# Performance work log

Measured on AMD Instinct MI355X. Metric: run time of the kernel, lower is better.

Reference implementation:

```python
import math
import jax
import jax.numpy as jnp
from jax import lax
import numpy as np

D_MODEL = 1024
BATCH = 2
SEQ = 8192
DEPTH = 4

GRID_W = 64
CTX_LEN = 256
N_MOD = 9
N_NORMS = 6
D_FF = 2816
MACARON_W = 0.5
NORM_EPS = 1e-6
NEG_INF = -1e30

HY_CH = 256
HY_ORDER = 2
HY_EMB = 33
HY_FILT = 64
HY_SHORT = 3
HY_TARGET = 1e-2
HY_FAST = 0.3
HY_SLOW = 1.5

RW_HEADS = 6
RW_HD = 64
RW_W = RW_HEADS * RW_HD
RW_DECAY_LORA = 64
RW_AAA_LORA = 64
RW_GATE_LORA = 128
RW_GN_EPS = 64e-5
ROPE_BASE = 10000.0

NA_HEADS = 6
NA_HD = 64
NA_W = NA_HEADS * NA_HD
WIN_ROWS = 8
WIN_COLS = 16
COL_BLOCK = 16
COL_BAND = 32

MIX_W = HY_CH + RW_W + NA_W
HY_IN = (HY_ORDER + 1) * HY_CH
RW_IN = 3 * RW_W + 2 * RW_DECAY_LORA + 2 * RW_AAA_LORA + RW_GATE_LORA
NA_IN = 3 * NA_W
IN_W = HY_IN + RW_IN + NA_IN


def rmsnorm(x, g):
    xf = x.astype(jnp.float32)
    y = xf * lax.rsqrt(jnp.mean(xf * xf, axis=-1, keepdims=True) + NORM_EPS)
    return (y * g.astype(jnp.float32)).astype(x.dtype)


def modulate(x, shift, scale):
    return x * (1 + scale) + shift


def swiglu(u, w_gu, w_dn):
    gate, up = jnp.split(u @ w_gu, 2, axis=-1)
    return (jax.nn.silu(gate) * up) @ w_dn


def ffn_sublayer(h, shift, scale, gate, g_pre, g_post, w_gu, w_dn):
    u = modulate(rmsnorm(h, g_pre), shift, scale)
    return h + MACARON_W * gate * rmsnorm(swiglu(u, w_gu, w_dn), g_post)


def centred_depthwise_conv(x, w, b):
    k = w.shape[0]
    half = k // 2
    L = x.shape[1]
    xp = jnp.pad(x, ((0, 0), (half, half), (0, 0)))
    return sum(xp[:, j:j + L] * w[j] for j in range(k)) + b


def neighbour_tokens(x):
    xp = jnp.pad(x, ((0, 0), (1, 1), (0, 0)))
    return xp[:, :-2], xp[:, 2:]


def axial_rope_tables(L, hd):
    nf = hd // 4
    t = jnp.arange(L)
    row = (t // GRID_W).astype(jnp.float32)
    col = (t % GRID_W).astype(jnp.float32)
    inv = ROPE_BASE ** (-jnp.arange(nf, dtype=jnp.float32) / nf)
    ang_r = row[:, None] * inv
    ang_c = col[:, None] * inv
    ang = jnp.concatenate([ang_r, ang_r, ang_c, ang_c], axis=-1)
    return jnp.cos(ang), jnp.sin(ang)


def apply_rope(x, cos, sin):
    sh = x.shape
    L, hd = cos.shape
    xa = x.reshape(sh[:-1] + (2, 2, hd // 4))
    rot = jnp.stack([-xa[..., 1, :], xa[..., 0, :]], axis=-2).reshape(sh)
    bshape = (1, L) + (1,) * (x.ndim - 3) + (hd,)
    return (x * cos.reshape(bshape) + rot * sin.reshape(bshape)).astype(x.dtype)


def hyena_filters(L, w1, b1, w2, b2, w3, freq):
    f32 = jnp.float32
    t = jnp.linspace(0.0, 1.0, L, dtype=f32)[:, None]
    bands = (HY_EMB - 1) // 2
    ang = 2.0 * math.pi * jnp.arange(L, dtype=f32)[:, None] / L
    fr = jnp.linspace(1e-4, bands - 1, bands, dtype=f32)[None, :]
    z = jnp.concatenate([t, jnp.cos(fr * ang), -jnp.sin(fr * ang)], axis=-1)
    fq = freq.astype(f32)
    h = jnp.sin(fq * (z @ w1.astype(f32) + b1.astype(f32)))
    h = jnp.sin(fq * (h @ w2.astype(f32) + b2.astype(f32)))
    h = (h @ w3.astype(f32)).reshape(L, HY_ORDER, 2, HY_CH)
    deltas = jnp.abs(jnp.linspace(math.log(HY_TARGET) / HY_SLOW, math.log(HY_TARGET) / HY_FAST, HY_CH, dtype=f32))
    return h * jnp.exp(-t * deltas)[:, None, None, :]


def bidir_long_conv(u, h_fwd, h_bwd, bias):
    L = u.shape[1]
    n = 2 * L
    k = jnp.concatenate([h_fwd, jnp.zeros_like(h_fwd[:1]), h_bwd[:0:-1]], axis=0)
    uf = u.astype(jnp.float32)
    y = jnp.fft.irfft(jnp.fft.rfft(uf, n=n, axis=1) * jnp.fft.rfft(k, n=n, axis=0)[None], n=n, axis=1)[:, :L]
    return (y + uf * bias.astype(jnp.float32)).astype(u.dtype)


def hyena_mixer(p, conv_w, conv_b, filters, bias):
    v, *gates = jnp.split(centred_depthwise_conv(p, conv_w, conv_b), HY_ORDER + 1, axis=-1)
    z = v
    for o, gate in enumerate(gates):
        z = gate * bidir_long_conv(z, filters[:, o, 0], filters[:, o, 1], bias[o])
    return z


def l2_normalize(x):
    xf = x.astype(jnp.float32)
    n = jnp.sqrt(jnp.sum(xf * xf, axis=-1, keepdims=True))
    return (xf / jnp.maximum(n, 1e-12)).astype(x.dtype)


def rwkv_inputs(p, mu, w0, w2, a0, a2, g2, k_k, k_a, rope_cs):
    B, L, _ = p.shape
    prev, nxt = neighbour_tokens(p)
    xs = p + mu[0] * (prev - p) + mu[1] * (nxt - p)
    i1 = 3 * RW_W + 2 * RW_DECAY_LORA
    r, k, v, wd, ad, gd = jnp.split(xs, [RW_W, 2 * RW_W, 3 * RW_W, i1, i1 + 2 * RW_AAA_LORA], axis=-1)
    heads = lambda t: t.reshape(t.shape[:-1] + (RW_HEADS, RW_HD))
    g = jax.nn.sigmoid(gd) @ g2
    wd = jnp.tanh(wd.reshape(B, L, 2, RW_DECAY_LORA))
    logw = -jax.nn.softplus(-(w0 + jnp.einsum('bldr,drc->bldc', wd, w2))) - 0.5
    decay = jnp.exp(-jnp.exp(logw.astype(jnp.float32)))
    a = jax.nn.sigmoid(a0 + jnp.einsum('bldr,drc->bldc', ad.reshape(B, L, 2, RW_AAA_LORA), a2))
    kk = l2_normalize(heads(k * k_k))
    k_dir = heads(k[:, :, None] * (1 + (a - 1) * k_a))
    b = kk[:, :, None] * heads(a)
    r, v = heads(r), heads(v)
    r_s, kk_s, k_s, b_s = r, kk, k_dir, b
    if rope_cs is not None:
        r_s, kk_s, k_s, b_s = (apply_rope(t, rope_cs[0], rope_cs[1]) for t in (r, kk, k_dir, b))
    return (r_s, heads(decay), k_s, v, -kk_s, b_s), (r, k_dir, v, g)


def wkv7_scan(state0, scan_in, d, reverse, emit):
    r, decay, k, v, a, b = scan_in
    seq = tuple(jnp.moveaxis(t.astype(jnp.float32), 1, 0) for t in (r, decay[:, :, d], k[:, :, d], v, a, b[:, :, d]))

    def step(S, inp):
        r_t, w_t, k_t, v_t, a_t, b_t = inp
        sa = jnp.einsum('bhij,bhj->bhi', S, a_t)
        S = S * w_t[:, :, None, :] + sa[..., None] * b_t[:, :, None, :] + v_t[..., None] * k_t[:, :, None, :]
        return S, (jnp.einsum('bhij,bhj->bhi', S, r_t) if emit else None)

    S, ys = lax.scan(step, state0, seq, reverse=reverse)
    return S, (jnp.moveaxis(ys, 0, 1) if emit else None)


def rwkv_output(y_f, y_b, out_in, r_k, ln_w, ln_b):
    r, k_dir, v, g = out_in
    B, L = y_f.shape[:2]
    y = y_f + y_b
    mean = jnp.mean(y, axis=-1, keepdims=True)
    var = jnp.mean(jnp.square(y - mean), axis=-1, keepdims=True)
    y = ((y - mean) * lax.rsqrt(var + RW_GN_EPS)).reshape(B, L, RW_W) * ln_w + ln_b
    bonus = jnp.sum(r[:, :, None] * k_dir * r_k, axis=(2, 4))[..., None] * v
    return (y.astype(g.dtype) + bonus.reshape(B, L, RW_W)) * g


def natten_column_tables():
    ncb = GRID_W // COL_BLOCK
    qcols = np.arange(GRID_W).reshape(ncb, COL_BLOCK)
    win0 = np.clip(qcols - WIN_COLS // 2, 0, GRID_W - WIN_COLS)
    band0 = np.clip(np.arange(ncb) * COL_BLOCK - WIN_COLS // 2, 0, GRID_W - COL_BAND)
    band_cols = band0[:, None] + np.arange(COL_BAND)
    kc = band_cols[:, None, :]
    valid = (kc >= win0[..., None]) & (kc < win0[..., None] + WIN_COLS)
    col_off = np.clip(kc - qcols[..., None] + WIN_COLS - 1, 0, 2 * WIN_COLS - 2)
    return band_cols, valid, col_off


def natten_latent(q, k, v, k_ctx, v_ctx, rpb):
    B, L = q.shape[:2]
    rows = L // GRID_W
    kr = min(WIN_ROWS, rows)
    ncb = GRID_W // COL_BLOCK
    band_cols, valid, col_off = natten_column_tables()
    valid = jnp.asarray(valid)
    grid = lambda t: t.reshape(B, rows, GRID_W, NA_HEADS, NA_HD)
    qg, kg, vg = grid(q), grid(k), grid(v)
    scale = NA_HD ** -0.5
    n_loc = kr * COL_BAND

    def row_block(i):
        start = jnp.clip(i - WIN_ROWS // 2, 0, rows - kr)
        q_i = lax.dynamic_index_in_dim(qg, i, axis=1, keepdims=False).reshape(B, ncb, COL_BLOCK, NA_HEADS, NA_HD)
        k_i = jnp.take(lax.dynamic_slice_in_dim(kg, start, kr, axis=1), band_cols, axis=2)
        v_i = jnp.take(lax.dynamic_slice_in_dim(vg, start, kr, axis=1), band_cols, axis=2)
        row_off = start + jnp.arange(kr) - i + WIN_ROWS - 1
        bias = jnp.transpose(rpb[:, row_off][:, :, col_off], (0, 2, 3, 1, 4))
        s_loc = jnp.einsum('bnqhd,brnkhd->bhnqrk', q_i, k_i).astype(jnp.float32) * scale + bias.astype(jnp.float32)
        s_loc = jnp.where(valid[:, :, None, :], s_loc, NEG_INF)
        s_ctx = jnp.einsum('bnqhd,bchd->bhnqc', q_i, k_ctx).astype(jnp.float32) * scale
        s = jnp.concatenate([s_loc.reshape(B, NA_HEADS, ncb, COL_BLOCK, n_loc), s_ctx], axis=-1)
        p = jax.nn.softmax(s, axis=-1).astype(v.dtype)
        p_loc = p[..., :n_loc].reshape(B, NA_HEADS, ncb, COL_BLOCK, kr, COL_BAND)
        o = jnp.einsum('bhnqrk,brnkhd->bnqhd', p_loc, v_i) + jnp.einsum('bhnqc,bchd->bnqhd', p[..., n_loc:], v_ctx)
        return o.reshape(B, GRID_W, NA_W)

    out = lax.map(row_block, jnp.arange(rows))
    return jnp.moveaxis(out, 0, 1).reshape(B, L, NA_W)


def context_attention(q, k, v):
    B, Lc = q.shape[:2]
    s = jnp.einsum('bqhd,bkhd->bhqk', q, k).astype(jnp.float32) * NA_HD ** -0.5
    p = jax.nn.softmax(s, axis=-1).astype(v.dtype)
    return jnp.einsum('bhqk,bkhd->bqhd', p, v).reshape(B, Lc, NA_W)


# ... rest of the reference not shown
```

## Files before the change

### kernel.hip

```cpp
#include <hip/hip_runtime.h>
#include <hip/hip_cooperative_groups.h>
#include <cstdio>
namespace cg = cooperative_groups;
__device__ __forceinline__ int otid() { int t = threadIdx.x; asm volatile("" : "+v"(t)); return t; }
namespace pg8 {
#define PG8_LAS __attribute__((address_space(3)))
typedef unsigned short bf16_t;
typedef short bf16x8 __attribute__((ext_vector_type(8)));
typedef float f32x4 __attribute__((ext_vector_type(4)));
typedef unsigned u32x4 __attribute__((ext_vector_type(4)));
constexpr int BM = 256, BK = 64, HALF = 128, HTB = HALF * BK * 2  , STAGE_BYTES = 8 * HTB, NXCD = 8, WGM = 8;

__host__ __device__ __forceinline__ int lds_byte(int r, int c) { const int st = (r >> 4) * 2 + (c >> 5), rr = r & 15, cc = c & 31, ob = rr * 64 + cc * 2; return st * 1024 + (ob ^ (((ob >> 9) & 1) << 5)); }
__host__ __device__ __forceinline__ void stage_rc(int b, int& R, int& C) { const int st = b / 1024, sb = b % 1024, swz = sb ^ (((sb >> 9) & 1) << 5); R = (st >> 1) * 16 + swz / 64; C = (st & 1) * 32 + (swz % 64) / 2; }
__host__ __device__ __forceinline__ int perm32(int rho) { const int n = rho >> 4, i = rho & 15; return 8 * (i >> 2) + 4 * n + (i & 3); }

struct Unit { int pm, pn; };
struct Gemm { const bf16_t* A; const bf16_t* Bt; int M, N, K; };
struct StaticOrder {
    int nM, nN, nwg, G, c;
    __host__ __device__ void init(int M, int N, int G_, int c_) { nM = M / BM; nN = N / BM; nwg = nM * nN; G = G_; c = c_; }
    __host__ __device__ bool next(int i, Unit& u) const {
        const long L = (long)i * G + c; if (L >= nwg) return false;
        int wgid = (int)L; { const int q = nwg / NXCD, r = nwg % NXCD, xcd = wgid % NXCD, off = wgid / NXCD; wgid = (xcd < r ? xcd * (q + 1) : r * (q + 1) + (xcd - r) * q) + off; }
// ... 346 lines not shown
#pragma unroll
              for (int i = 0; i < 64; ++i) c += __shfl(h1, i) * w2f[i * 64 + lane];
              hl[lane * 32 + p] = sinf(fq * c); }
          __syncthreads();
          float acc0[32], acc1[32];
#pragma unroll
          for (int p = 0; p < 32; ++p) { acc0[p] = 0.f; acc1[p] = 0.f; }
#pragma unroll 2
          for (int i = 0; i < 64; ++i) { const float wa = w3[(size_t)i * 1024 + tid], wb = w3[(size_t)i * 1024 + 512 + tid];
#pragma unroll
              for (int p4 = 0; p4 < 8; ++p4) { const f32x4 hv = *(const LAS f32x4*)(hl + i * 32 + p4 * 4);
                  acc0[p4 * 4 + 0] += hv.x * wa; acc0[p4 * 4 + 1] += hv.y * wa; acc0[p4 * 4 + 2] += hv.z * wa; acc0[p4 * 4 + 3] += hv.w * wa;
                  acc1[p4 * 4 + 0] += hv.x * wb; acc1[p4 * 4 + 1] += hv.y * wb; acc1[p4 * 4 + 2] += hv.z * wb; acc1[p4 * 4 + 3] += hv.w * wb; } }
          const float dl = hy_delta(tid & 255), sc = task < 256 ? (1.0f / NFFT) : 1.0f, invL = 1.0f / (float)(L - 1);
          bf16_t* dst = task < 256 ? (bf16_t*)(ws + WS_FILT) + (size_t)tid * SEQ + n0 : (bf16_t*)(ws + WS_FILTC) + (size_t)tid * CTX + n0;
          const size_t cstep = task < 256 ? (size_t)512 * SEQ : (size_t)512 * CTX;
#pragma unroll
          for (int p8 = 0; p8 < 4; ++p8) { float d[8];
#pragma unroll
              for (int k = 0; k < 8; ++k) d[k] = __expf(-((float)(n0 + p8 * 8 + k) * invL) * dl) * sc;
              u32x4 w; w.x = cvt_pk_bf16(acc0[p8 * 8 + 0] * d[0], acc0[p8 * 8 + 1] * d[1]); w.y = cvt_pk_bf16(acc0[p8 * 8 + 2] * d[2], acc0[p8 * 8 + 3] * d[3]);
              w.z = cvt_pk_bf16(acc0[p8 * 8 + 4] * d[4], acc0[p8 * 8 + 5] * d[5]); w.w = cvt_pk_bf16(acc0[p8 * 8 + 6] * d[6], acc0[p8 * 8 + 7] * d[7]);
              *(u32x4*)(dst + p8 * 8) = w;
              w.x = cvt_pk_bf16(acc1[p8 * 8 + 0] * d[0], acc1[p8 * 8 + 1] * d[1]); w.y = cvt_pk_bf16(acc1[p8 * 8 + 2] * d[2], acc1[p8 * 8 + 3] * d[3]);
              w.z = cvt_pk_bf16(acc1[p8 * 8 + 4] * d[4], acc1[p8 * 8 + 5] * d[5]); w.w = cvt_pk_bf16(acc1[p8 * 8 + 6] * d[6], acc1[p8 * 8 + 7] * d[7]);
              *(u32x4*)(dst + cstep + p8 * 8) = w; }
      }
      __syncthreads(); }
}

__device__ __forceinline__ void ph_rowpass(const Params& P, int mode, int lpost, int gate_i, int gpost_i, float ps, int lpre, int gpre_i, int shift_i, int scale_i) {
    const int tid = otid(), lane = tid & 63, gw = blockIdx.x * NWAVE + (tid >> 6), nw = gridDim.x * NWAVE;
    const float* modv = (const float*)(P.ws + WS_MODV);
    float* H = (float*)(P.ws + WS_H); const float* Y = (const float*)(P.ws + WS_Y); bf16_t* U = (bf16_t*)(P.ws + WS_U);
    int cur_s = -1;
    float4 A[4], Bv[4], Cv[4];
#pragma unroll
    for (int j = 0; j < 4; ++j) { A[j] = make_float4(0.f, 0.f, 0.f, 0.f); Bv[j] = A[j]; Cv[j] = A[j]; }
    for (int row = gw; row < T; row += nw) {
        const int s = row < SEQ ? 0 : (row < TL ? 1 : 2);
        if (s != cur_s) { cur_s = s;
#pragma unroll
            for (int j = 0; j < 4; ++j) { const int e = lane * 4 + 256 * j;
                if (mode != 0) { const float4 g = *(const float4*)(modv + ((size_t)lpost * 3 + s) * NMOD + gate_i * D + e); const float4 gp = *(const float4*)(P.in[I_NORMG] + ((size_t)lpost * 6 + gpost_i) * D + e);
                    A[j] = make_float4(ps * g.x * gp.x, ps * g.y * gp.y, ps * g.z * gp.z, ps * g.w * gp.w); }
                if (mode != 2) { const float4 sc = *(const float4*)(modv + ((size_t)lpre * 3 + s) * NMOD + scale_i * D + e); const float4 gq = *(const float4*)(P.in[I_NORMG] + ((size_t)lpre * 6 + gpre_i) * D + e);
                    Bv[j] = make_float4(gq.x * (1.f + sc.x), gq.y * (1.f + sc.y), gq.z * (1.f + sc.z), gq.w * (1.f + sc.w));
                    Cv[j] = *(const float4*)(modv + ((size_t)lpre * 3 + s) * NMOD + shift_i * D + e); } } }
        float4 h[4];
        if (mode == 0) { const float* src = row < TL ? P.in[I_X] + (size_t)row * D : P.in[I_CTX] + (size_t)(row - TL) * D;
#pragma unroll
            for (int j = 0; j < 4; ++j) h[j] = *(const float4*)(src + lane * 4 + 256 * j);
        } else {
            float4 y[4]; float ss = 0.f;
#pragma unroll
            for (int j = 0; j < 4; ++j) { h[j] = *(const float4*)(H + (size_t)row * D + lane * 4 + 256 * j); y[j] = *(const float4*)(Y + (size_t)row * D + lane * 4 + 256 * j);
                ss += y[j].x * y[j].x + y[j].y * y[j].y + y[j].z * y[j].z + y[j].w * y[j].w; }
            ss = wsum(ss); const float r = rsqrtf(ss * (1.0f / D) + NORM_EPS);
#pragma unroll
            for (int j = 0; j < 4; ++j) { h[j].x += A[j].x * (y[j].x * r); h[j].y += A[j].y * (y[j].y * r); h[j].z += A[j].z * (y[j].z * r); h[j].w += A[j].w * (y[j].w * r); }
        }
        if (mode == 2) { if (row < TL) {
#pragma unroll
                for (int j = 0; j < 4; ++j) *(float4*)(P.out + (size_t)row * D + lane * 4 + 256 * j) = h[j]; }
            continue; }
        float s2 = 0.f;
#pragma unroll
        for (int j = 0; j < 4; ++j) { *(float4*)(H + (size_t)row * D + lane * 4 + 256 * j) = h[j]; s2 += h[j].x * h[j].x + h[j].y * h[j].y + h[j].z * h[j].z + h[j].w * h[j].w; }
        s2 = wsum(s2); const float r2 = rsqrtf(s2 * (1.0f / D) + NORM_EPS);
#pragma unroll
        for (int j = 0; j < 4; ++j) { u32x2 w; w.x = cvt_pk_bf16(h[j].x * r2 * Bv[j].x + Cv[j].x, h[j].y * r2 * Bv[j].y + Cv[j].y); w.y = cvt_pk_bf16(h[j].z * r2 * Bv[j].z + Cv[j].z, h[j].w * r2 * Bv[j].w + Cv[j].w);
            *(u32x2*)(U + (size_t)row * D + lane * 4 + 256 * j) = w; }
    }
}

struct EpiGU {
    static constexpr bool PERM = true, AFTER_DRAIN = false;
    bf16_t* O;
    __device__ __forceinline__ void operator()(const f32x4 (&acc)[2][2][4][2], const pg8::Unit& u, int wr, int wc, int fr, int fq) const {
        const int row0 = u.pm * 256 + wr * 64 + fr, col0 = u.pn * 128 + wc * 32 + 8 * fq;
#pragma unroll
        for (int ai = 0; ai < 2; ++ai)
#pragma unroll
            for (int m = 0; m < 4; ++m) { float o[8];
#pragma unroll
                for (int n = 0; n < 2; ++n)
#pragma unroll
                    for (int j = 0; j < 4; ++j) { const float g = acc[ai][0][m][n][j], up = acc[ai][1][m][n][j]; o[n * 4 + j] = g * __builtin_amdgcn_rcpf(1.0f + __expf(-g)) * up; }
                u32x4 w; w.x = cvt_pk_bf16(o[0], o[1]); w.y = cvt_pk_bf16(o[2], o[3]); w.z = cvt_pk_bf16(o[4], o[5]); w.w = cvt_pk_bf16(o[6], o[7]);
                *(u32x4*)(O + (size_t)(row0 + ai * 128 + m * 16) * DFF + col0) = w; }
    }
};
struct EpiF32 {
    static constexpr bool PERM = false, AFTER_DRAIN = false;
    float* C;
    __device__ __forceinline__ void operator()(const f32x4 (&acc)[2][2][4][2], const pg8::Unit& u, int wr, int wc, int fr, int fq) const {
        const int row0 = u.pm * 256 + wr * 64 + fr, col0 = u.pn * 256 + wc * 32 + 4 * fq;
#pragma unroll
        for (int ai = 0; ai < 2; ++ai)
#pragma unroll
            for (int m = 0; m < 4; ++m) { float* rowp = C + (size_t)(row0 + ai * 128 + m * 16) * D + col0;
#pragma unroll
                for (int bj = 0; bj < 2; ++bj)
#pragma unroll
                    for (int n = 0; n < 2; ++n) *(f32x4*)(rowp + bj * 128 + n * 16) = acc[ai][bj][m][n]; }
    }
};
struct EpiWin {
    static constexpr bool PERM = true, AFTER_DRAIN = false;
    bf16_t* PHYT; bf16_t* PRW; bf16_t* PNA;
    __device__ __forceinline__ void operator()(const f32x4 (&acc)[2][2][4][2], const pg8::Unit& u, int wr, int wc, int fr, int fq) const {
        const int row0 = u.pm * 256 + wr * 64 + fr;
        if (u.pn < 3) {
#pragma unroll
            for (int bj = 0; bj < 2; ++bj) { bf16_t* cp = PHYT + (size_t)(u.pn * 256 + bj * 128 + wc * 32 + 8 * fq) * T + row0;
#pragma unroll
                for (int ai = 0; ai < 2; ++ai)
#pragma unroll
                    for (int m = 0; m < 4; ++m) { const f32x4 v0 = acc[ai][bj][m][0], v1 = acc[ai][bj][m][1]; bf16_t* rp = cp + ai * 128 + m * 16;
                        const unsigned w0 = cvt_pk_bf16(v0[0], v0[1]), w1 = cvt_pk_bf16(v0[2], v0[3]), w2 = cvt_pk_bf16(v1[0], v1[1]), w3 = cvt_pk_bf16(v1[2], v1[3]);
                        rp[0] = (bf16_t)w0; rp[(size_t)T] = (bf16_t)(w0 >> 16); rp[(size_t)2 * T] = (bf16_t)w1; rp[(size_t)3 * T] = (bf16_t)(w1 >> 16);
                        rp[(size_t)4 * T] = (bf16_t)w2; rp[(size_t)5 * T] = (bf16_t)(w2 >> 16); rp[(size_t)6 * T] = (bf16_t)w3; rp[(size_t)7 * T] = (bf16_t)(w3 >> 16); } }
            return; }
        bf16_t* base; int ld, cbase;
        if (u.pn < 9) { base = PRW; ld = RW_IN; cbase = u.pn * 256 - HY_IN; }
        else { base = PNA; ld = NA_IN; cbase = u.pn * 256 - HY_IN - RW_IN; }
        const int nbj = (u.pn == 13) ? 1 : 2;
#pragma unroll
        for (int ai = 0; ai < 2; ++ai)
#pragma unroll
            for (int m = 0; m < 4; ++m)
#pragma unroll
                for (int bj = 0; bj < 2; ++bj) { if (bj < nbj) { const f32x4 v0 = acc[ai][bj][m][0], v1 = acc[ai][bj][m][1];
                    u32x4 w; w.x = cvt_pk_bf16(v0[0], v0[1]); w.y = cvt_pk_bf16(v0[2], v0[3]); w.z = cvt_pk_bf16(v1[0], v1[1]); w.w = cvt_pk_bf16(v1[2], v1[3]);
                    *(u32x4*)(base + (size_t)(row0 + ai * 128 + m * 16) * ld + cbase + bj * 128 + wc * 32 + 8 * fq) = w; } }
    }
};
struct EpiLora {
// ... 239 lines not shown
    sum += __shfl_xor(sum, 16); sum += __shfl_xor(sum, 32);
    const float inv = 1.0f / sum;
    f32x4 ot[4];
#pragma unroll
    for (int q = 0; q < 4; ++q) ot[q] = (f32x4){0.f, 0.f, 0.f, 0.f};
    const bf16_t* VTL = (const bf16_t*)(P.ws + WS_VTL) + ((size_t)(b * 6 + h) * 64) * SEQ; const bf16_t* VTC = (const bf16_t*)(P.ws + WS_VTC) + ((size_t)(b * 6 + h) * 64) * CTX;
    if (lat) {
#pragma unroll
        for (int m = 0; m < 8; ++m) { const int tk = (start + m) * 64 + band0 + fq * 4;
            u32x4 pw; pw.x = cvt_pk_bf16(sc[2 * m][0], sc[2 * m][1]); pw.y = cvt_pk_bf16(sc[2 * m][2], sc[2 * m][3]); pw.z = cvt_pk_bf16(sc[2 * m + 1][0], sc[2 * m + 1][1]); pw.w = cvt_pk_bf16(sc[2 * m + 1][2], sc[2 * m + 1][3]);
            const bf16x8 pb = __builtin_bit_cast(bf16x8, pw);
#pragma unroll
            for (int q = 0; q < 4; ++q) { const bf16_t* vp = VTL + (size_t)(q * 16 + fr) * SEQ + tk; const u32x2 v0 = *(const u32x2*)vp, v1 = *(const u32x2*)(vp + 16);
                u32x4 vw; vw.x = v0.x; vw.y = v0.y; vw.z = v1.x; vw.w = v1.y;
                ot[q] = __builtin_amdgcn_mfma_f32_16x16x32_bf16(__builtin_bit_cast(bf16x8, vw), pb, ot[q], 0, 0, 0); }
            if (m & 1) asm volatile("" ::: "memory"); }
    }
#pragma unroll
    for (int m = 0; m < 8; ++m) { const int tk = 32 * m + fq * 4;
        u32x4 pw; pw.x = cvt_pk_bf16(sc[16 + 2 * m][0], sc[16 + 2 * m][1]); pw.y = cvt_pk_bf16(sc[16 + 2 * m][2], sc[16 + 2 * m][3]); pw.z = cvt_pk_bf16(sc[17 + 2 * m][0], sc[17 + 2 * m][1]); pw.w = cvt_pk_bf16(sc[17 + 2 * m][2], sc[17 + 2 * m][3]);
        const bf16x8 pb = __builtin_bit_cast(bf16x8, pw);
#pragma unroll
        for (int q = 0; q < 4; ++q) { const bf16_t* vp = VTC + (size_t)(q * 16 + fr) * CTX + tk; const u32x2 v0 = *(const u32x2*)vp, v1 = *(const u32x2*)(vp + 16);
            u32x4 vw; vw.x = v0.x; vw.y = v0.y; vw.z = v1.x; vw.w = v1.y;
            ot[q] = __builtin_amdgcn_mfma_f32_16x16x32_bf16(__builtin_bit_cast(bf16x8, vw), pb, ot[q], 0, 0, 0); }
        if (m & 1) asm volatile("" ::: "memory"); }
#pragma unroll
    for (int q = 0; q < 4; ++q) { u32x2 w; w.x = cvt_pk_bf16(ot[q][0] * inv, ot[q][1] * inv); w.y = cvt_pk_bf16(ot[q][2] * inv, ot[q][3] * inv);
        *(u32x2*)(MIX + (size_t)(qtok0 + fr) * D + 640 + h * 64 + q * 16 + fq * 4) = w; }
}

__device__ __forceinline__ void fft_fwd(float2* X) {
#pragma unroll 1
    for (int lq = 12; lq >= 0; lq -= 2) { const int q = 1 << lq;
        for (int j = otid(); j < NFFT / 4; j += NTHR) { const int lo = j & (q - 1), base = ((j >> lq) << (lq + 2)) | lo;
            const float2 x0 = X[base], x1 = X[base + q], x2 = X[base + 2 * q], x3 = X[base + 3 * q];
            const float fr = (float)lo / (float)(4 * q); const float c = __builtin_amdgcn_cosf(fr), s = __builtin_amdgcn_sinf(fr), c2 = c * c - s * s, s2 = 2.f * c * s;
            const float a0x = x0.x + x2.x, a0y = x0.y + x2.y, dx = x0.x - x2.x, dy = x0.y - x2.y;
            const float a2x = dx * c + dy * s, a2y = dy * c - dx * s;
            const float a1x = x1.x + x3.x, a1y = x1.y + x3.y, ex = x1.x - x3.x, ey = x1.y - x3.y;
            const float mx = ex * c + ey * s, my = ey * c - ex * s;
            const float a3x = my, a3y = -mx;
            const float fx = a0x - a1x, fy = a0y - a1y, gx = a2x - a3x, gy = a2y - a3y;
            X[base] = make_float2(a0x + a1x, a0y + a1y); X[base + q] = make_float2(fx * c2 + fy * s2, fy * c2 - fx * s2);
            X[base + 2 * q] = make_float2(a2x + a3x, a2y + a3y); X[base + 3 * q] = make_float2(gx * c2 + gy * s2, gy * c2 - gx * s2); }
        __syncthreads(); }
}
__device__ __forceinline__ void fft_inv(float2* X) {
#pragma unroll 1
    for (int lq = 0; lq <= 12; lq += 2) { const int q = 1 << lq;
        for (int j = otid(); j < NFFT / 4; j += NTHR) { const int lo = j & (q - 1), base = ((j >> lq) << (lq + 2)) | lo;
            const float2 y0 = X[base], y1 = X[base + q], y2 = X[base + 2 * q], y3 = X[base + 3 * q];
            const float fr = (float)lo / (float)(4 * q); const float c = __builtin_amdgcn_cosf(fr), s = __builtin_amdgcn_sinf(fr), c2 = c * c - s * s, s2 = 2.f * c * s;
            const float tx = y1.x * c2 - y1.y * s2, ty = y1.x * s2 + y1.y * c2;
            const float a0x = y0.x + tx, a0y = y0.y + ty, a1x = y0.x - tx, a1y = y0.y - ty;
            const float ux = y3.x * c2 - y3.y * s2, uy = y3.x * s2 + y3.y * c2;
            const float a2x = y2.x + ux, a2y = y2.y + uy, a3x = y2.x - ux, a3y = y2.y - uy;
            const float vx = a2x * c - a2y * s, vy = a2x * s + a2y * c;
            const float mx = a3x * c - a3y * s, my = a3x * s + a3y * c;
            const float wx = -my, wy = mx;
            X[base] = make_float2(a0x + vx, a0y + vy); X[base + 2 * q] = make_float2(a0x - vx, a0y - vy);
            X[base + q] = make_float2(a1x + wx, a1y + wy); X[base + 3 * q] = make_float2(a1x - wx, a1y - wy); }
        __syncthreads(); }
}
__device__ __forceinline__ float hy_delta(int c) { const float lo = -4.605170185988091f / 1.5f, hi = -4.605170185988091f / 0.3f; return fabsf(lo + (float)c * ((hi - lo) / 255.0f)); }
__device__ __forceinline__ float hy_short(const bf16_t* PHYT, const float* cw, const float* cb, int row, int col) {
    bool hp, hn; row_nbrs(row, hp, hn);
    const bf16_t* p = PHYT + (size_t)col * T + row;
    float v = cb[col] + cw[HY_IN + col] * bf2f(p[0]);
    if (hp) v += cw[col] * bf2f(p[-1]);
    if (hn) v += cw[2 * HY_IN + col] * bf2f(p[1]);
    return v;
}
__device__ __forceinline__ void hy_spec_task(const Params& P, int l, int o, int c, float2* X, float* ex_) {
    const int tid = otid();
    const bf16_t* ff = (const bf16_t*)(P.ws + WS_FILT) + (size_t)(o * 512 + c) * SEQ; const bf16_t* fb = ff + (size_t)256 * SEQ;
    for (int n = tid; n < SEQ; n += NTHR) {
        X[n] = make_float2(bf2f(ff[n]), 0.f);
        if (n > 0) X[NFFT - n] = make_float2(bf2f(fb[n]), 0.f); else X[SEQ] = make_float2(0.f, 0.f); }
    __syncthreads();
    fft_fwd(X);
    float2* spec = (float2*)(P.ws + WS_SPEC) + (size_t)(o * 256 + c) * NFFT;
    for (int i = tid; i < NFFT; i += NTHR) spec[i] = X[i];
    __syncthreads();
}
__device__ __forceinline__ void hy_conv_core(const Params& P, int o, int c, float2* X) {
    fft_fwd(X);
    const float2* spec = (const float2*)(P.ws + WS_SPEC) + (size_t)(o * 256 + c) * NFFT;
    for (int i = otid(); i < NFFT; i += NTHR) { const float2 a = X[i], k = spec[i]; X[i] = make_float2(a.x * k.x - a.y * k.y, a.x * k.y + a.y * k.x); }
    __syncthreads();
    fft_inv(X);
}
__device__ __forceinline__ void hy_task1(const Params& P, int l, int c, float2* X, float* ex) {
    const int tid = otid();
    const bf16_t* PHY = (const bf16_t*)(P.ws + WS_PHY); const float* cw = P.in[I_HCW] + (size_t)l * 3 * HY_IN; const float* cb = P.in[I_HCB] + (size_t)l * HY_IN;
    const float bias0 = P.in[I_HBIAS][(size_t)l * 2 * HYC + c], bias1 = P.in[I_HBIAS][(size_t)l * 2 * HYC + HYC + c];
    for (int n = tid; n < SEQ; n += NTHR) { X[n] = make_float2(hy_short(PHY, cw, cb, n, c), hy_short(PHY, cw, cb, SEQ + n, c)); X[SEQ + n] = make_float2(0.f, 0.f); }
    __syncthreads();
    hy_conv_core(P, 0, c, X);
    float* Z1 = (float*)(P.ws + WS_Z1) + (size_t)c * NB * SEQ;
    for (int n = tid; n < SEQ; n += NTHR) { const float2 y = X[n];
        const float v0 = hy_short(PHY, cw, cb, n, c), v1 = hy_short(PHY, cw, cb, SEQ + n, c), g0 = hy_short(PHY, cw, cb, n, HYC + c), g1 = hy_short(PHY, cw, cb, SEQ + n, HYC + c);
        Z1[n] = g0 * (y.x + bias0 * v0); Z1[SEQ + n] = g1 * (y.y + bias0 * v1); }
    __syncthreads();
    float* f = (float*)X;
    float* vv = f, *x1 = f + 512, *x2 = f + 1024, *hf = f + 1536  , *z1 = f + 2560;
    const bf16_t* fc = (const bf16_t*)(P.ws + WS_FILTC);
    { const int b = tid >> 8, t = tid & 255, row = TL + b * CTX + t;
      vv[tid] = hy_short(PHY, cw, cb, row, c); x1[tid] = hy_short(PHY, cw, cb, row, HYC + c); x2[tid] = hy_short(PHY, cw, cb, row, 2 * HYC + c);
      for (int q = tid; q < 1024; q += NTHR) { const int od = q >> 8, n = q & 255; hf[q] = bf2f(fc[(size_t)(od * 256 + c) * CTX + n]); } }
    __syncthreads();
    { const int b = tid >> 8, t = tid & 255; float y = bias0 * vv[tid];
      for (int s = 0; s <= t; ++s) y += hf[t - s] * vv[b * 256 + s];
      for (int s = t + 1; s < CTX; ++s) y += hf[256 + s - t] * vv[b * 256 + s];
      z1[tid] = x1[tid] * y; }
    __syncthreads();
    { const int b = tid >> 8, t = tid & 255; float y = bias1 * z1[tid];
      for (int s = 0; s <= t; ++s) y += hf[512 + t - s] * z1[b * 256 + s];
      for (int s = t + 1; s < CTX; ++s) y += hf[768 + s - t] * z1[b * 256 + s];
      bf16_t* MIX = (bf16_t*)(P.ws + WS_U); MIX[(size_t)(TL + b * CTX + t) * D + c] = f2bf(x2[tid] * y); }
    __syncthreads();
}
__device__ __forceinline__ void hy_task2(const Params& P, int l, int c, float2* X) {
    const int tid = otid();
    const bf16_t* PHY = (const bf16_t*)(P.ws + WS_PHY); const float* cw = P.in[I_HCW] + (size_t)l * 3 * HY_IN; const float* cb = P.in[I_HCB] + (size_t)l * HY_IN;
    const float bias1 = P.in[I_HBIAS][(size_t)l * 2 * HYC + HYC + c];
    const float* Z1 = (const float*)(P.ws + WS_Z1) + (size_t)c * NB * SEQ;
    for (int n = tid; n < SEQ; n += NTHR) { X[n] = make_float2(Z1[n], Z1[SEQ + n]); X[SEQ + n] = make_float2(0.f, 0.f); }
    __syncthreads();
    hy_conv_core(P, 1, c, X);
    bf16_t* MIX = (bf16_t*)(P.ws + WS_U);
    for (int n = tid; n < SEQ; n += NTHR) { const float2 y = X[n];
        const float g0 = hy_short(PHY, cw, cb, n, 2 * HYC + c), g1 = hy_short(PHY, cw, cb, SEQ + n, 2 * HYC + c);
        MIX[(size_t)n * D + c] = f2bf(g0 * (y.x + bias1 * Z1[n])); MIX[(size_t)(SEQ + n) * D + c] = f2bf(g1 * (y.y + bias1 * Z1[SEQ + n])); }
    __syncthreads();
}

constexpr int SEGC = 256, NSEG = 33, SCH = 4;
typedef float f32x2v __attribute__((ext_vector_type(2)));
template <bool IDENT>
__device__ __forceinline__ void scan_seg(const Params& P, int chain, int g, float* ring_  ) {
    const ldsfp ring = vlds(ring_);
    const int lane = otid() & 63;
    const int d = chain & 1, h = (chain >> 1) % 6, b = chain / 12;
    const float* DEC = (const float*)(P.ws + WS_DECAY) + (size_t)d * T * 384; const bf16_t* KKS = (const bf16_t*)(P.ws + WS_KKS); const bf16_t* RS = (const bf16_t*)(P.ws + WS_RS);
    const bf16_t* VS = (const bf16_t*)(P.ws + WS_VS); const bf16_t* KS = (const bf16_t*)(P.ws + WS_KS) + (size_t)d * T * 384; const bf16_t* BS = (const bf16_t*)(P.ws + WS_BS) + (size_t)d * T * 384;
    float* YD = (float*)(P.ws + WS_YDIR) + (size_t)d * T * 384;
    bf16_t* E = (bf16_t*)(P.ws + WS_E) + (size_t)chain * SEQ * 64;
    const int step0 = g == 0 ? 0 : CTX + (g - 1) * SEGC;
    f32x2v S0[32], S1[32];
#pragma unroll
    for (int j = 0; j < 32; ++j) { S0[j] = (f32x2v){0.f, 0.f}; S1[j] = (f32x2v){(2 * j == lane) ? 1.f : 0.f, (2 * j + 1 == lane) ? 1.f : 0.f}; }
    float pw[SCH], pa[SCH], pb[SCH], pk[SCH], pr[SCH], pv[SCH]; int po[SCH];
#pragma unroll
    for (int s = 0; s < SCH; ++s) { const int o = scan_row(b, d, step0 + s) * 384 + h * 64 + lane; po[s] = o;
        pw[s] = DEC[o]; pa[s] = bf2f(KKS[o]); pb[s] = bf2f(BS[o]); pk[s] = bf2f(KS[o]); pr[s] = bf2f(RS[o]); pv[s] = bf2f(VS[o]); }
    for (int c = 0; c < SEGC / SCH; ++c) {
        float cv[SCH]; int co[SCH];
        asm volatile("s_waitcnt lgkmcnt(0)" ::: "memory");
#pragma unroll
        for (int s = 0; s < SCH; ++s) { const ldsfp sv = ring + s * 320; sv[lane] = pw[s]; sv[64 + lane] = pa[s]; sv[128 + lane] = pb[s]; sv[192 + lane] = pk[s]; sv[256 + lane] = pr[s]; cv[s] = pv[s]; co[s] = po[s]; }
        asm volatile("s_waitcnt lgkmcnt(0)" ::: "memory");
        if (c + 1 < SEGC / SCH) {
#pragma unroll
            for (int s = 0; s < SCH; ++s) { const int o = scan_row(b, d, step0 + (c + 1) * SCH + s) * 384 + h * 64 + lane; po[s] = o;
                pw[s] = DEC[o]; pa[s] = bf2f(KKS[o]); pb[s] = bf2f(BS[o]); pk[s] = bf2f(KS[o]); pr[s] = bf2f(RS[o]); pv[s] = bf2f(VS[o]); } }
// ... 126 lines not shown
    extern __shared__ __attribute__((aligned(16))) unsigned char smem[];
    cg::grid_group grid = cg::this_grid();
    LAS unsigned char* lds3 = (LAS unsigned char*)smem;
    float* ldsf = (float*)smem; float2* X = (float2*)smem; float* ex = (float*)(smem + LDS_MAIN);
    { volatile LAS unsigned* st = (volatile LAS unsigned*)(lds3 + LDS_MAIN + 4096); if (threadIdx.x == 0) { st[0] = 0u; st[1] = 0u; } }
    __syncthreads();
    XcdBarrier xbar = xcd_barrier_post((unsigned*)(((const Params*)fresh_params())->ws + WS_BAR), (volatile LAS unsigned*)(lds3 + LDS_MAIN + 4096));
    int ph = 0;
#ifndef REP_GEMM
#define REP_GEMM 1
#endif
#ifndef REP_SCAN
#define REP_SCAN 1
#endif
#ifndef REP_MISC
#define REP_MISC 1
#endif
#ifndef REP_HY
#define REP_HY 1
#endif
#define PHASE_BEGIN if (ph >= ph_lo && ph < ph_hi) { const Params& P = *fresh_params(); unsigned char* ws = P.ws; (void)ws;
#ifndef REP_SYNC
#define REP_SYNC 1
#endif
#define PHASE_END   if (ph + 1 < ph_hi) { for (int rs_ = 0; rs_ < REP_SYNC; ++rs_) { if (ph == 0) grid.sync(); else xcd_barrier(xbar); } } } ++ph;
    PHASE_BEGIN ph_modv(P, ldsf); PHASE_END
    for (int l = 0; l < DEPTH; ++l) {
        PHASE_BEGIN
            for (int rep_ = 0; rep_ < REP_MISC; ++rep_) ph_prep(P, l, ldsf);
            if (l == 0) ph_rowpass(P, 0, 0, 0, 0, 0.f, 0, 0, 0, 1);
            else ph_rowpass(P, 1, l - 1, 8, 5, 0.5f, l, 0, 0, 1);
        PHASE_END
        PHASE_BEGIN { EpiGU E{(bf16_t*)(ws + WS_ACT)}; for (int rep_ = 0; rep_ < REP_GEMM; ++rep_) run_gemm(lds3, (const bf16_t*)(ws + WS_U), (const bf16_t*)(ws + WS_WGU1), T, 2 * DFF, D, E); } PHASE_END
        PHASE_BEGIN { EpiF32 E{(float*)(ws + WS_Y)}; for (int rep_ = 0; rep_ < REP_GEMM; ++rep_) run_gemm(lds3, (const bf16_t*)(ws + WS_ACT), (const bf16_t*)(ws + WS_WDN1), T, D, DFF, E); } PHASE_END
        PHASE_BEGIN ph_rowpass(P, 1, l, 2, 1, 0.5f, l, 2, 3, 4); PHASE_END
        PHASE_BEGIN { EpiWin E{(bf16_t*)(ws + WS_PHY), (bf16_t*)(ws + WS_PRW), (bf16_t*)(ws + WS_PNA)}; for (int rep_ = 0; rep_ < REP_GEMM; ++rep_) run_gemm(lds3, (const bf16_t*)(ws + WS_U), (const bf16_t*)(ws + WS_WIN), T, INWP, D, E); } PHASE_END
        PHASE_BEGIN
            for (int rep_ = 0; rep_ < REP_MISC; ++rep_) { ph_loraprep(P, l);
            for (int it = blockIdx.x; it < NB * 128 * 6 + NB * 4 * 6; it += gridDim.x) vt_tile(P, it, (unsigned short*)smem); }
            for (int rep_ = 0; rep_ < REP_HY; ++rep_) for (int it = blockIdx.x; it < 512; it += gridDim.x) hy_spec_task(P, l, it >> 8, it & 255, X, ex);
        PHASE_END
        PHASE_BEGIN { EpiLora E{(bf16_t*)(ws + WS_LORAO), (bf16_t*)(ws + WS_GATE)};
            for (int rep_ = 0; rep_ < REP_GEMM; ++rep_) run_gemm(lds3, (const bf16_t*)(ws + WS_ALORA), (const bf16_t*)(ws + WS_WLORA), T, 2048, 384, E); } PHASE_END
        PHASE_BEGIN
            for (int rep_ = 0; rep_ < REP_MISC; ++rep_) ph_rwkvprep(P, l);
            for (int rep_ = 0; rep_ < REP_HY; ++rep_) for (int c = blockIdx.x; c < HYC; c += gridDim.x) hy_task1(P, l, c, X, ex);
        PHASE_END
        PHASE_BEGIN {
            const int wv = __builtin_amdgcn_readfirstlane(otid() >> 6);
            if (wv < 4) { const int k = wv * (int)gridDim.x + (int)blockIdx.x;
                if (k < 24 * NSEG) { const int chain = k / NSEG, g = k % NSEG; float* ring = ldsf + wv * (SCH * 320);
                    for (int rep_ = 0; rep_ < REP_SCAN; ++rep_) { if (g == 0) scan_seg<false>(P, chain, g, ring); else scan_seg<true>(P, chain, g, ring); } } }
            else for (int it = (wv - 4) * (int)gridDim.x + (int)blockIdx.x; it < NAT_TASKS; it += 4 * (int)gridDim.x) natten_task(P, l, it);
        } PHASE_END
        PHASE_BEGIN
            if (blockIdx.x < 24) scan_combine(P, blockIdx.x, ldsf);
            else for (int rep_ = 0; rep_ < REP_HY; ++rep_) for (int c = blockIdx.x - 24; c < HYC; c += gridDim.x - 24) hy_task2(P, l, c, X);
        PHASE_END
        PHASE_BEGIN for (int rep_ = 0; rep_ < REP_MISC; ++rep_) ph_rwkvout(P, l, ldsf); PHASE_END
        PHASE_BEGIN { EpiF32 E{(float*)(ws + WS_Y)}; for (int rep_ = 0; rep_ < REP_GEMM; ++rep_) run_gemm(lds3, (const bf16_t*)(ws + WS_U), (const bf16_t*)(ws + WS_WOUT), T, D, D, E); } PHASE_END
        PHASE_BEGIN ph_rowpass(P, 1, l, 5, 3, 1.0f, l, 4, 6, 7); PHASE_END
        PHASE_BEGIN { EpiGU E{(bf16_t*)(ws + WS_ACT)}; for (int rep_ = 0; rep_ < REP_GEMM; ++rep_) run_gemm(lds3, (const bf16_t*)(ws + WS_U), (const bf16_t*)(ws + WS_WGU2), T, 2 * DFF, D, E); } PHASE_END
        PHASE_BEGIN { EpiF32 E{(float*)(ws + WS_Y)}; for (int rep_ = 0; rep_ < REP_GEMM; ++rep_) run_gemm(lds3, (const bf16_t*)(ws + WS_ACT), (const bf16_t*)(ws + WS_WDN2), T, D, DFF, E); } PHASE_END
    }
    PHASE_BEGIN ph_rowpass(P, 2, DEPTH - 1, 8, 5, 0.5f, 0, 0, 0, 0); PHASE_END
#undef PHASE_BEGIN
#undef PHASE_END
}
constexpr int N_PHASES = 1 + DEPTH * 15 + 1;

extern "C" void kernel_launch(void* const* d_in, const int* in_sizes, int n_in, void* d_out, int out_size, void* d_ws, size_t ws_size, hipStream_t stream) {
    static int grid = 0;
    if (grid == 0) {
        if (n_in != 34 || ws_size < WS_END) { fprintf(stderr, "kernel_launch: need 34 inputs and %zu bytes of workspace; got %d, %zu\n", (size_t)WS_END, n_in, ws_size); grid = -1; return; }
        int dev = 0, cus = 0, per_cu = 0;
        hipGetDevice(&dev); hipDeviceGetAttribute(&cus, hipDeviceAttributeMultiprocessorCount, dev);
        if (hipFuncSetAttribute((const void*)fwd_megakernel, hipFuncAttributeMaxDynamicSharedMemorySize, LDS_BYTES) != hipSuccess) { fprintf(stderr, "kernel_launch: hipFuncSetAttribute failed\n"); grid = -1; return; }
        if (hipOccupancyMaxActiveBlocksPerMultiprocessor(&per_cu, (const void*)fwd_megakernel, NTHR, LDS_BYTES) != hipSuccess || per_cu < 1) { fprintf(stderr, "kernel_launch: occupancy query says %d\n", per_cu); per_cu = 1; }
        (void)hipGetLastError();
        grid = cus;
    }
    if (grid < 0) return;
    if (hipMemsetAsync((char*)d_ws + WS_BAR, 0, (size_t)XCD_BAR_WORDS * 4, stream) != hipSuccess) { fprintf(stderr, "kernel_launch: memset of the barrier words failed\n"); return; }
    Params p{};
    for (int i = 0; i < 34; ++i) p.in[i] = (const float*)d_in[i];
    p.out = (float*)d_out; p.ws = (unsigned char*)d_ws;
#if MK_SPLIT
    for (int ph = 0; ph < N_PHASES; ++ph) { int lo = ph, hi = ph + 1; hipLaunchKernelGGL(fwd_megakernel, dim3(grid), dim3(NTHR), LDS_BYTES, stream, p, lo, hi); }
#else
    int lo = 0, hi = N_PHASES;
    void* args[] = {&p, &lo, &hi};
    hipError_t e = hipLaunchCooperativeKernel((const void*)fwd_megakernel, dim3(grid), dim3(NTHR), args, LDS_BYTES, stream);
    if (e != hipSuccess) fprintf(stderr, "cooperative launch failed: %s (grid %d)\n", hipGetErrorString(e), grid);
#endif
}
```

Measured before the change: 9.115 ms.

## Store GEMM residual outputs as bf16 and specialize hyena short-conv taps

The f32 epilogue of the down/out GEMMs now writes bf16 using the permuted fragment layout, and the row pass reads bf16 Y. This halves the bytes written and re-read for the intermediate. Separately, the hyena short-conv loads its tap weights once per channel and reads the latency-dimension neighbours with simple boundary checks. The FFT twiddle division is also replaced by a multiply with a precomputed reciprocal. Rounding Y to bf16 before the post-norm adds a small precision loss.

```diff
diff --git a/kernel.hip b/kernel.hip
--- a/kernel.hip
+++ b/kernel.hip
@@ -402,7 +402,7 @@
 __device__ __forceinline__ void ph_rowpass(const Params& P, int mode, int lpost, int gate_i, int gpost_i, float ps, int lpre, int gpre_i, int shift_i, int scale_i) {
     const int tid = otid(), lane = tid & 63, gw = blockIdx.x * NWAVE + (tid >> 6), nw = gridDim.x * NWAVE;
     const float* modv = (const float*)(P.ws + WS_MODV);
-    float* H = (float*)(P.ws + WS_H); const float* Y = (const float*)(P.ws + WS_Y); bf16_t* U = (bf16_t*)(P.ws + WS_U);
+    float* H = (float*)(P.ws + WS_H); const bf16_t* Y = (const bf16_t*)(P.ws + WS_Y); bf16_t* U = (bf16_t*)(P.ws + WS_U);
     int cur_s = -1;
     float4 A[4], Bv[4], Cv[4];
 #pragma unroll
@@ -424,7 +424,7 @@
         } else {
             float4 y[4]; float ss = 0.f;
 #pragma unroll
-            for (int j = 0; j < 4; ++j) { h[j] = *(const float4*)(H + (size_t)row * D + lane * 4 + 256 * j); y[j] = *(const float4*)(Y + (size_t)row * D + lane * 4 + 256 * j);
+            for (int j = 0; j < 4; ++j) { h[j] = *(const float4*)(H + (size_t)row * D + lane * 4 + 256 * j); { const u32x2 yw = *(const u32x2*)(Y + (size_t)row * D + lane * 4 + 256 * j); y[j] = make_float4(lo_bf(yw.x), hi_bf(yw.x), lo_bf(yw.y), hi_bf(yw.y)); }
                 ss += y[j].x * y[j].x + y[j].y * y[j].y + y[j].z * y[j].z + y[j].w * y[j].w; }
             ss = wsum(ss); const float r = rsqrtf(ss * (1.0f / D) + NORM_EPS);
 #pragma unroll
@@ -462,18 +462,18 @@
     }
 };
 struct EpiF32 {
-    static constexpr bool PERM = false, AFTER_DRAIN = false;
-    float* C;
+    static constexpr bool PERM = true, AFTER_DRAIN = false;
+    bf16_t* C;
     __device__ __forceinline__ void operator()(const f32x4 (&acc)[2][2][4][2], const pg8::Unit& u, int wr, int wc, int fr, int fq) const {
-        const int row0 = u.pm * 256 + wr * 64 + fr, col0 = u.pn * 256 + wc * 32 + 4 * fq;
+        const int row0 = u.pm * 256 + wr * 64 + fr, col0 = u.pn * 256 + wc * 32 + 8 * fq;
 #pragma unroll
         for (int ai = 0; ai < 2; ++ai)
 #pragma unroll
-            for (int m = 0; m < 4; ++m) { float* rowp = C + (size_t)(row0 + ai * 128 + m * 16) * D + col0;
-#pragma unroll
-                for (int bj = 0; bj < 2; ++bj)
-#pragma unroll
-                    for (int n = 0; n < 2; ++n) *(f32x4*)(rowp + bj * 128 + n * 16) = acc[ai][bj][m][n]; }
+            for (int m = 0; m < 4; ++m) { bf16_t* rowp = C + (size_t)(row0 + ai * 128 + m * 16) * D + col0;
+#pragma unroll
+                for (int bj = 0; bj < 2; ++bj) { const f32x4 v0 = acc[ai][bj][m][0], v1 = acc[ai][bj][m][1];
+                    u32x4 w; w.x = cvt_pk_bf16(v0[0], v0[1]); w.y = cvt_pk_bf16(v0[2], v0[3]); w.z = cvt_pk_bf16(v1[0], v1[1]); w.w = cvt_pk_bf16(v1[2], v1[3]);
+                    *(u32x4*)(rowp + bj * 128) = w; } }
     }
 };
 struct EpiWin {
@@ -779,10 +779,10 @@
 
 __device__ __forceinline__ void fft_fwd(float2* X) {
 #pragma unroll 1
-    for (int lq = 12; lq >= 0; lq -= 2) { const int q = 1 << lq;
+    for (int lq = 12; lq >= 0; lq -= 2) { const int q = 1 << lq; const float rq = 1.0f / (float)(4 * q);
         for (int j = otid(); j < NFFT / 4; j += NTHR) { const int lo = j & (q - 1), base = ((j >> lq) << (lq + 2)) | lo;
             const float2 x0 = X[base], x1 = X[base + q], x2 = X[base + 2 * q], x3 = X[base + 3 * q];
-            const float fr = (float)lo / (float)(4 * q); const float c = __builtin_amdgcn_cosf(fr), s = __builtin_amdgcn_sinf(fr), c2 = c * c - s * s, s2 = 2.f * c * s;
+            const float fr = (float)lo * rq; const float c = __builtin_amdgcn_cosf(fr), s = __builtin_amdgcn_sinf(fr), c2 = c * c - s * s, s2 = 2.f * c * s;
             const float a0x = x0.x + x2.x, a0y = x0.y + x2.y, dx = x0.x - x2.x, dy = x0.y - x2.y;
             const float a2x = dx * c + dy * s, a2y = dy * c - dx * s;
             const float a1x = x1.x + x3.x, a1y = x1.y + x3.y, ex = x1.x - x3.x, ey = x1.y - x3.y;
@@ -795,10 +795,10 @@
 }
 __device__ __forceinline__ void fft_inv(float2* X) {
 #pragma unroll 1
-    for (int lq = 0; lq <= 12; lq += 2) { const int q = 1 << lq;
+    for (int lq = 0; lq <= 12; lq += 2) { const int q = 1 << lq; const float rq = 1.0f / (float)(4 * q);
         for (int j = otid(); j < NFFT / 4; j += NTHR) { const int lo = j & (q - 1), base = ((j >> lq) << (lq + 2)) | lo;
             const float2 y0 = X[base], y1 = X[base + q], y2 = X[base + 2 * q], y3 = X[base + 3 * q];
-            const float fr = (float)lo / (float)(4 * q); const float c = __builtin_amdgcn_cosf(fr), s = __builtin_amdgcn_sinf(fr), c2 = c * c - s * s, s2 = 2.f * c * s;
+            const float fr = (float)lo * rq; const float c = __builtin_amdgcn_cosf(fr), s = __builtin_amdgcn_sinf(fr), c2 = c * c - s * s, s2 = 2.f * c * s;
             const float tx = y1.x * c2 - y1.y * s2, ty = y1.x * s2 + y1.y * c2;
             const float a0x = y0.x + tx, a0y = y0.y + ty, a1x = y0.x - tx, a1y = y0.y - ty;
             const float ux = y3.x * c2 - y3.y * s2, uy = y3.x * s2 + y3.y * c2;
@@ -819,6 +819,13 @@
     if (hn) v += cw[2 * HY_IN + col] * bf2f(p[1]);
     return v;
 }
+struct HyTap { float w0, w1, w2, b; };
+__device__ __forceinline__ HyTap hy_tap(const float* cw, const float* cb, int col) { HyTap t; t.w0 = cw[col]; t.w1 = cw[HY_IN + col]; t.w2 = cw[2 * HY_IN + col]; t.b = cb[col]; return t; }
+__device__ __forceinline__ float hy_lat(const bf16_t* colp, int b, int n, const HyTap t) {
+    const bf16_t* p = colp + b * SEQ + n;
+    const float xm = bf2f(p[n > 0 ? -1 : 0]), x0 = bf2f(p[0]), xp = bf2f(p[n < SEQ - 1 ? 1 : 0]);
+    return t.b + t.w1 * x0 + (n > 0 ? t.w0 * xm : 0.f) + (n < SEQ - 1 ? t.w2 * xp : 0.f);
+}
 __device__ __forceinline__ void hy_spec_task(const Params& P, int l, int o, int c, float2* X, float* ex_) {
     const int tid = otid();
     const bf16_t* ff = (const bf16_t*)(P.ws + WS_FILT) + (size_t)(o * 512 + c) * SEQ; const bf16_t* fb = ff + (size_t)256 * SEQ;
@@ -842,12 +849,15 @@
     const int tid = otid();
     const bf16_t* PHY = (const bf16_t*)(P.ws + WS_PHY); const float* cw = P.in[I_HCW] + (size_t)l * 3 * HY_IN; const float* cb = P.in[I_HCB] + (size_t)l * HY_IN;
     const float bias0 = P.in[I_HBIAS][(size_t)l * 2 * HYC + c], bias1 = P.in[I_HBIAS][(size_t)l * 2 * HYC + HYC + c];
-    for (int n = tid; n < SEQ; n += NTHR) { X[n] = make_float2(hy_short(PHY, cw, cb, n, c), hy_short(PHY, cw, cb, SEQ + n, c)); X[SEQ + n] = make_float2(0.f, 0.f); }
+    const HyTap tv = hy_tap(cw, cb, c), tg1 = hy_tap(cw, cb, HYC + c); const bf16_t* colv = PHY + (size_t)c * T; const bf16_t* colg1 = PHY + (size_t)(HYC + c) * T;
+#pragma unroll 4
+    for (int n = tid; n < SEQ; n += NTHR) { X[n] = make_float2(hy_lat(colv, 0, n, tv), hy_lat(colv, 1, n, tv)); X[SEQ + n] = make_float2(0.f, 0.f); }
     __syncthreads();
     hy_conv_core(P, 0, c, X);
     float* Z1 = (float*)(P.ws + WS_Z1) + (size_t)c * NB * SEQ;
+#pragma unroll 4
     for (int n = tid; n < SEQ; n += NTHR) { const float2 y = X[n];
-        const float v0 = hy_short(PHY, cw, cb, n, c), v1 = hy_short(PHY, cw, cb, SEQ + n, c), g0 = hy_short(PHY, cw, cb, n, HYC + c), g1 = hy_short(PHY, cw, cb, SEQ + n, HYC + c);
+        const float v0 = hy_lat(colv, 0, n, tv), v1 = hy_lat(colv, 1, n, tv), g0 = hy_lat(colg1, 0, n, tg1), g1 = hy_lat(colg1, 1, n, tg1);
         Z1[n] = g0 * (y.x + bias0 * v0); Z1[SEQ + n] = g1 * (y.y + bias0 * v1); }
     __syncthreads();
     float* f = (float*)X;
@@ -877,8 +887,10 @@
     __syncthreads();
     hy_conv_core(P, 1, c, X);
     bf16_t* MIX = (bf16_t*)(P.ws + WS_U);
+    const HyTap tg2 = hy_tap(cw, cb, 2 * HYC + c); const bf16_t* colg2 = PHY + (size_t)(2 * HYC + c) * T;
+#pragma unroll 4
     for (int n = tid; n < SEQ; n += NTHR) { const float2 y = X[n];
-        const float g0 = hy_short(PHY, cw, cb, n, 2 * HYC + c), g1 = hy_short(PHY, cw, cb, SEQ + n, 2 * HYC + c);
+        const float g0 = hy_lat(colg2, 0, n, tg2), g1 = hy_lat(colg2, 1, n, tg2);
         MIX[(size_t)n * D + c] = f2bf(g0 * (y.x + bias1 * Z1[n])); MIX[(size_t)(SEQ + n) * D + c] = f2bf(g1 * (y.y + bias1 * Z1[SEQ + n])); }
     __syncthreads();
 }
@@ -1071,7 +1083,7 @@
             else ph_rowpass(P, 1, l - 1, 8, 5, 0.5f, l, 0, 0, 1);
         PHASE_END
         PHASE_BEGIN { EpiGU E{(bf16_t*)(ws + WS_ACT)}; for (int rep_ = 0; rep_ < REP_GEMM; ++rep_) run_gemm(lds3, (const bf16_t*)(ws + WS_U), (const bf16_t*)(ws + WS_WGU1), T, 2 * DFF, D, E); } PHASE_END
-        PHASE_BEGIN { EpiF32 E{(float*)(ws + WS_Y)}; for (int rep_ = 0; rep_ < REP_GEMM; ++rep_) run_gemm(lds3, (const bf16_t*)(ws + WS_ACT), (const bf16_t*)(ws + WS_WDN1), T, D, DFF, E); } PHASE_END
+        PHASE_BEGIN { EpiF32 E{(bf16_t*)(ws + WS_Y)}; for (int rep_ = 0; rep_ < REP_GEMM; ++rep_) run_gemm(lds3, (const bf16_t*)(ws + WS_ACT), (const bf16_t*)(ws + WS_WDN1), T, D, DFF, E); } PHASE_END
         PHASE_BEGIN ph_rowpass(P, 1, l, 2, 1, 0.5f, l, 2, 3, 4); PHASE_END
         PHASE_BEGIN { EpiWin E{(bf16_t*)(ws + WS_PHY), (bf16_t*)(ws + WS_PRW), (bf16_t*)(ws + WS_PNA)}; for (int rep_ = 0; rep_ < REP_GEMM; ++rep_) run_gemm(lds3, (const bf16_t*)(ws + WS_U), (const bf16_t*)(ws + WS_WIN), T, INWP, D, E); } PHASE_END
         PHASE_BEGIN
@@ -1097,10 +1109,10 @@
             else for (int rep_ = 0; rep_ < REP_HY; ++rep_) for (int c = blockIdx.x - 24; c < HYC; c += gridDim.x - 24) hy_task2(P, l, c, X);
         PHASE_END
         PHASE_BEGIN for (int rep_ = 0; rep_ < REP_MISC; ++rep_) ph_rwkvout(P, l, ldsf); PHASE_END
-        PHASE_BEGIN { EpiF32 E{(float*)(ws + WS_Y)}; for (int rep_ = 0; rep_ < REP_GEMM; ++rep_) run_gemm(lds3, (const bf16_t*)(ws + WS_U), (const bf16_t*)(ws + WS_WOUT), T, D, D, E); } PHASE_END
+        PHASE_BEGIN { EpiF32 E{(bf16_t*)(ws + WS_Y)}; for (int rep_ = 0; rep_ < REP_GEMM; ++rep_) run_gemm(lds3, (const bf16_t*)(ws + WS_U), (const bf16_t*)(ws + WS_WOUT), T, D, D, E); } PHASE_END
         PHASE_BEGIN ph_rowpass(P, 1, l, 5, 3, 1.0f, l, 4, 6, 7); PHASE_END
         PHASE_BEGIN { EpiGU E{(bf16_t*)(ws + WS_ACT)}; for (int rep_ = 0; rep_ < REP_GEMM; ++rep_) run_gemm(lds3, (const bf16_t*)(ws + WS_U), (const bf16_t*)(ws + WS_WGU2), T, 2 * DFF, D, E); } PHASE_END
-        PHASE_BEGIN { EpiF32 E{(float*)(ws + WS_Y)}; for (int rep_ = 0; rep_ < REP_GEMM; ++rep_) run_gemm(lds3, (const bf16_t*)(ws + WS_ACT), (const bf16_t*)(ws + WS_WDN2), T, D, DFF, E); } PHASE_END
+        PHASE_BEGIN { EpiF32 E{(bf16_t*)(ws + WS_Y)}; for (int rep_ = 0; rep_ < REP_GEMM; ++rep_) run_gemm(lds3, (const bf16_t*)(ws + WS_ACT), (const bf16_t*)(ws + WS_WDN2), T, D, DFF, E); } PHASE_END
     }
     PHASE_BEGIN ph_rowpass(P, 2, DEPTH - 1, 8, 5, 0.5f, 0, 0, 0, 0); PHASE_END
 #undef PHASE_BEGIN
```

Result: faster. 8.685 ms (-4.7%).
